# Kernel optimization log

Hardware: AMD Instinct MI355X
Metric: run time of the kernel (lower is better)

## Reference

```python
"""One inference step of a hybrid diffusion / flow-matching backbone (interleaved short-conv / chunked-gMLP / MLA trunk, context as an un-noised prefix).

Inputs:
  x_prompt  (BATCH, SEQ, D_MODEL)          context tokens of new requests (group i)
  x_sample  (DEC_BATCH, DEC_SEQ, D_MODEL)  noisy latent tokens, flattened GRID_W-wide grid (group ii)
  cache_ckv (DEC_BATCH, N_MLA_LAYERS, PAST_LEN, KV_RANK)  cached normalised compressed context KV latents
  cache_kpe (DEC_BATCH, N_MLA_LAYERS, PAST_LEN, QK_ROPE)  cached decoupled context keys (un-rotated: context has no position)
  c         (DEC_BATCH, D_MODEL)  conditioning vectors of the latent requests
  c_ctx     (D_MODEL,)            learned constant conditioning vector of context tokens
  followed by the weights.
Output tuple (y_prompt, y_sample, new_ckv, new_kpe):
  y_prompt (BATCH, SEQ, D_MODEL)
  y_sample (DEC_BATCH, DEC_SEQ, D_MODEL)
  new_ckv  (BATCH, N_MLA_LAYERS, SEQ, KV_RANK)
  new_kpe  (BATCH, N_MLA_LAYERS, SEQ, QK_ROPE)
Layer i uses token mixer i % 3 (0: short gated conv, 1: chunked gMLP, 2: multi-head latent attention), followed by a squared-ReLU MLP.
"""
import jax, jax.numpy as jnp
from jax import lax

D_MODEL = 2048
BATCH = 32
SEQ = 256
DEPTH = 4
DEC_BATCH = 4
DEC_SEQ = 2048
PAST_LEN = 512

GRID_W = 64
N_MIXERS = 3
N_CONV_LAYERS = (DEPTH + 2) // 3
N_GMLP_LAYERS = (DEPTH + 1) // 3
N_MLA_LAYERS = DEPTH // 3
CONV_WIDTH = 3
CHUNK = 128
GMLP_WIDTH = D_MODEL
GMLP_GROUPS = 16
GMLP_GROUP_DIM = GMLP_WIDTH // GMLP_GROUPS
N_HEADS = 16
QK_NOPE = 128
QK_ROPE = 64
V_DIM = 128
Q_RANK = 512
KV_RANK = 512
ROPE_THETA = 10000.0
D_FF = 4 * D_MODEL
N_MOD = 6
EPS = 1e-6
Q_BLOCK = 128


def rms_norm(x, g):
    x32 = x.astype(jnp.float32)
    y = x32 * lax.rsqrt(jnp.mean(x32 * x32, axis=-1, keepdims=True) + EPS)
    return (y * g.astype(jnp.float32)).astype(x.dtype)


def modulate(h, shift, scale):
    return h * (1 + scale) + shift


def short_conv_mixer(h, w_in, w_conv, w_out):
    L = h.shape[1]
    bg, cg, hv = jnp.split(h @ w_in, 3, axis=-1)
    pad = CONV_WIDTH // 2
    zp = jnp.pad(cg * hv, ((0, 0), (pad, CONV_WIDTH - 1 - pad), (0, 0)))
    conv = sum(zp[:, k:k + L] * w_conv[k] for k in range(CONV_WIDTH))
    return (bg * conv) @ w_out


def chunk_gmlp_mixer(h, w_in, g_v, w_s, b_s, w_out):
    Bn, L, _ = h.shape
    u, v = jnp.split(h @ w_in, 2, axis=-1)
    v = rms_norm(v, g_v).reshape(Bn, L // CHUNK, CHUNK, GMLP_GROUPS, GMLP_GROUP_DIM)
    v = jnp.einsum('gpq,bnqgd->bnpgd', w_s, v) + b_s.T[:, :, None]
    return (u * v.reshape(Bn, L, GMLP_WIDTH)) @ w_out


def rope_tables(L):
    n_rows = L // GRID_W
    rows = jnp.broadcast_to(jnp.arange(n_rows)[:, None], (n_rows, GRID_W)).reshape(-1)
    cols = jnp.broadcast_to(jnp.arange(GRID_W)[None, :], (n_rows, GRID_W)).reshape(-1)
    nf = QK_ROPE // 4
    inv = 1.0 / (ROPE_THETA ** (jnp.arange(nf, dtype=jnp.float32) / nf))
    ang_r = rows.astype(jnp.float32)[:, None] * inv
    ang_c = cols.astype(jnp.float32)[:, None] * inv
    return (jnp.cos(ang_r), jnp.sin(ang_r), jnp.cos(ang_c), jnp.sin(ang_c))


def rotate(x, cos, sin):
    x1, x2 = jnp.split(x, 2, axis=-1)
    return jnp.concatenate([x1 * cos - x2 * sin, x1 * sin + x2 * cos], axis=-1)


def apply_rope_2d(x, tables):
    cr, sr, cc, sc = [t.reshape((t.shape[0],) + (1,) * (x.ndim - 3) + (t.shape[1],)).astype(x.dtype) for t in tables]
    xr, xc = jnp.split(x, 2, axis=-1)
    return jnp.concatenate([rotate(xr, cr, sr), rotate(xc, cc, sc)], axis=-1)


def mla_project(h, w_q_a, g_q, w_q_b, w_kv_a, g_kv):
    Bn, L, _ = h.shape
    q = (rms_norm(h @ w_q_a, g_q) @ w_q_b).reshape(Bn, L, N_HEADS, QK_NOPE + QK_ROPE)
    kv = h @ w_kv_a
    ckv = rms_norm(kv[..., :KV_RANK], g_kv)
    kpe = kv[..., KV_RANK:]
    return q[..., :QK_NOPE], q[..., QK_NOPE:], ckv, kpe


def mla_attend(q_nope, q_pe, ckv, kpe, w_kv_b, w_o):
    Bn, Lq = q_nope.shape[:2]
    Lk = ckv.shape[1]
    kv = (ckv @ w_kv_b).reshape(Bn, Lk, N_HEADS, QK_NOPE + V_DIM)
    k_nope, v = kv[..., :QK_NOPE], kv[..., QK_NOPE:]
    nb = Lq // Q_BLOCK
    scale = (QK_NOPE + QK_ROPE) ** -0.5

    def to_blocks(t):
        return jnp.moveaxis(t.reshape((Bn, nb, Q_BLOCK) + t.shape[2:]), 1, 0)

    def block(args):
        qn, qp = args
        s = jnp.einsum('bqhd,bkhd->bhqk', qn, k_nope) + jnp.einsum('bqhr,bkr->bhqk', qp, kpe)
        p = jax.nn.softmax(s.astype(jnp.float32) * scale, axis=-1).astype(v.dtype)
        return jnp.einsum('bhqk,bkhd->bqhd', p, v)

    o = lax.map(block, (to_blocks(q_nope), to_blocks(q_pe)))
    o = jnp.moveaxis(o, 0, 1).reshape(Bn, Lq, N_HEADS * V_DIM)
    return o @ w_o


def sq_relu_mlp(h, w1, w2):
    return jnp.square(jax.nn.relu(h @ w1)) @ w2


def setup_inputs(seed: int = 0) -> dict:
    key = jax.random.key(seed)
    ks = iter(jax.random.split(key, 32))

    def nrm(shape, scale=1.0):
        return jax.random.normal(next(ks), shape, jnp.float32) * scale

    D = D_MODEL
    return {
        'x_prompt': nrm((BATCH, SEQ, D)),
        'x_sample': nrm((DEC_BATCH, DEC_SEQ, D)),
        'cache_ckv': nrm((DEC_BATCH, N_MLA_LAYERS, PAST_LEN, KV_RANK)),
        'cache_kpe': nrm((DEC_BATCH, N_MLA_LAYERS, PAST_LEN, QK_ROPE)),
        'c': nrm((DEC_BATCH, D)),
        'c_ctx': nrm((D,)),
        'ada_w': nrm((DEPTH, D, N_MOD * D), 0.5 * D ** -0.5),
        'ada_b': nrm((DEPTH, N_MOD * D), 0.02),
        'norm1': 1.0 + nrm((DEPTH, D), 0.02),
        'norm2': 1.0 + nrm((DEPTH, D), 0.02),
        'conv_w_in': nrm((N_CONV_LAYERS, D, 3 * D), D ** -0.5),
        'conv_w': nrm((N_CONV_LAYERS, CONV_WIDTH, D), 0.5),
        'conv_w_out': nrm((N_CONV_LAYERS, D, D), D ** -0.5),
        'gmlp_w_in': nrm((N_GMLP_LAYERS, D, 2 * GMLP_WIDTH), D ** -0.5),
        'gmlp_g_v': 1.0 + nrm((N_GMLP_LAYERS, GMLP_WIDTH), 0.02),
        'gmlp_w_s': nrm((N_GMLP_LAYERS, GMLP_GROUPS, CHUNK, CHUNK), CHUNK ** -0.5),
        'gmlp_b_s': 1.0 + nrm((N_GMLP_LAYERS, GMLP_GROUPS, CHUNK), 0.1),
        'gmlp_w_out': nrm((N_GMLP_LAYERS, GMLP_WIDTH, D), GMLP_WIDTH ** -0.5),
        'mla_w_q_a': nrm((N_MLA_LAYERS, D, Q_RANK), D ** -0.5),
        'mla_g_q': 1.0 + nrm((N_MLA_LAYERS, Q_RANK), 0.02),
        'mla_w_q_b': nrm((N_MLA_LAYERS, Q_RANK, N_HEADS * (QK_NOPE + QK_ROPE)), Q_RANK ** -0.5),
        'mla_w_kv_a': nrm((N_MLA_LAYERS, D, KV_RANK + QK_ROPE), D ** -0.5),
        'mla_g_kv': 1.0 + nrm((N_MLA_LAYERS, KV_RANK), 0.02),
        'mla_w_kv_b': nrm((N_MLA_LAYERS, KV_RANK, N_HEADS * (QK_NOPE + V_DIM)), KV_RANK ** -0.5),
        'mla_w_o': nrm((N_MLA_LAYERS, N_HEADS * V_DIM, D), (N_HEADS * V_DIM) ** -0.5),
        'mlp_w1': nrm((DEPTH, D, D_FF), D ** -0.5),
        'mlp_w2': nrm((DEPTH, D_FF, D), 0.7 * D_FF ** -0.5),
        'final_norm': 1.0 + nrm((D,), 0.02),
    }


def reference(x_prompt, x_sample, cache_ckv, cache_kpe, c, c_ctx, ada_w, ada_b, norm1, norm2,
              conv_w_in, conv_w, conv_w_out, gmlp_w_in, gmlp_g_v, gmlp_w_s, gmlp_b_s, gmlp_w_out,
              mla_w_q_a, mla_g_q, mla_w_q_b, mla_w_kv_a, mla_g_kv, mla_w_kv_b, mla_w_o,
              mlp_w1, mlp_w2, final_norm):
    rope = rope_tables(x_sample.shape[1])
    xp, xs = x_prompt, x_sample
    new_ckv, new_kpe = [], []
    for i in range(DEPTH):
        mod_p = (jax.nn.silu(c_ctx) @ ada_w[i] + ada_b[i])[None, None, :]
        mod_s = (jax.nn.silu(c) @ ada_w[i] + ada_b[i])[:, None, :]
        sh1p, sc1p, g1p, sh2p, sc2p, g2p = jnp.split(mod_p, N_MOD, axis=-1)
        sh1s, sc1s, g1s, sh2s, sc2s, g2s = jnp.split(mod_s, N_MOD, axis=-1)
        hp = modulate(rms_norm(xp, norm1[i]), sh1p, sc1p)
        hs = modulate(rms_norm(xs, norm1[i]), sh1s, sc1s)
        kind, j = i % N_MIXERS, i // N_MIXERS
        if kind == 0:
            yp = short_conv_mixer(hp, conv_w_in[j], conv_w[j], conv_w_out[j])
            ys = short_conv_mixer(hs, conv_w_in[j], conv_w[j], conv_w_out[j])
        elif kind == 1:
            yp = chunk_gmlp_mixer(hp, gmlp_w_in[j], gmlp_g_v[j], gmlp_w_s[j], gmlp_b_s[j], gmlp_w_out[j])
            ys = chunk_gmlp_mixer(hs, gmlp_w_in[j], gmlp_g_v[j], gmlp_w_s[j], gmlp_b_s[j], gmlp_w_out[j])
        else:
            qn_p, qp_p, ckv_p, kpe_p = mla_project(hp, mla_w_q_a[j], mla_g_q[j], mla_w_q_b[j], mla_w_kv_a[j], mla_g_kv[j])
            yp = mla_attend(qn_p, qp_p, ckv_p, kpe_p, mla_w_kv_b[j], mla_w_o[j])
            new_ckv.append(ckv_p)
            new_kpe.append(kpe_p)
            qn_s, qp_s, ckv_s, kpe_s = mla_project(hs, mla_w_q_a[j], mla_g_q[j], mla_w_q_b[j], mla_w_kv_a[j], mla_g_kv[j])
            qp_s = apply_rope_2d(qp_s, rope)
            kpe_s = apply_rope_2d(kpe_s, rope)
            ckv_all = jnp.concatenate([cache_ckv[:, j], ckv_s], axis=1)
            kpe_all = jnp.concatenate([cache_kpe[:, j], kpe_s], axis=1)
            ys = mla_attend(qn_s, qp_s, ckv_all, kpe_all, mla_w_kv_b[j], mla_w_o[j])
        xp = xp + g1p * yp
        xs = xs + g1s * ys
        hp = modulate(rms_norm(xp, norm2[i]), sh2p, sc2p)
        hs = modulate(rms_norm(xs, norm2[i]), sh2s, sc2s)
        xp = xp + g2p * sq_relu_mlp(hp, mlp_w1[i], mlp_w2[i])
        xs = xs + g2s * sq_relu_mlp(hs, mlp_w1[i], mlp_w2[i])
    y_prompt = rms_norm(xp, final_norm)
    y_sample = rms_norm(xs, final_norm)
    return (y_prompt, y_sample, jnp.stack(new_ckv, axis=1), jnp.stack(new_kpe, axis=1))
```

## Files before the change

kernel.hip:

```cpp
#include <hip/hip_runtime.h>
#include <cstdio>
#include <cstdint>
namespace pg8 {
#define PG8_LAS __attribute__((address_space(3)))
typedef unsigned short bf16_t;
typedef short bf16x8 __attribute__((ext_vector_type(8)));
typedef float f32x4 __attribute__((ext_vector_type(4)));
typedef unsigned u32x4 __attribute__((ext_vector_type(4)));
constexpr int BM = 256, BK = 64, HALF = 128, HTB = HALF * BK * 2  , STAGE_BYTES = 8 * HTB, NXCD = 8, WGM = 8;

__host__ __device__ __forceinline__ int lds_byte(int r, int c) { const int st = (r >> 4) * 2 + (c >> 5), rr = r & 15, cc = c & 31, ob = rr * 64 + cc * 2; return st * 1024 + (ob ^ (((ob >> 9) & 1) << 5)); }
__host__ __device__ __forceinline__ void stage_rc(int b, int& R, int& C) { const int st = b / 1024, sb = b % 1024, swz = sb ^ (((sb >> 9) & 1) << 5); R = (st >> 1) * 16 + swz / 64; C = (st & 1) * 32 + (swz % 64) / 2; }
__host__ __device__ __forceinline__ int perm32(int rho) { const int n = rho >> 4, i = rho & 15; return 8 * (i >> 2) + 4 * n + (i & 3); }

struct Unit { int pm, pn; };
struct Gemm { const bf16_t* A; const bf16_t* Bt; int M, N, K, krep; };

struct StaticOrder {
    int nM, nN, nwg, G, c;
    __host__ __device__ void init(int M, int N, int G_, int c_) { nM = M / BM; nN = N / BM; nwg = nM * nN; G = G_; c = c_; }
    __host__ __device__ bool next(int i, Unit& u) const {
        const long L = (long)i * G + c; if (L >= nwg) return false;
        int wgid = (int)L; { const int q = nwg / NXCD, r = nwg % NXCD, xcd = wgid % NXCD, off = wgid / NXCD; wgid = (xcd < r ? xcd * (q + 1) : r * (q + 1) + (xcd - r) * q) + off; }
        const int nig = WGM * nN, gid = wgid / nig, fm = gid * WGM, gsz = (nM - fm) < WGM ? (nM - fm) : WGM;
// ... 14 lines not shown
    }
    __device__ __forceinline__ void a_ready(const Unit&) const {}
    __device__ __forceinline__ void done(const Unit&) const {}
};
#ifndef EPI_NT
#define EPI_NT 0
#endif
#ifndef EPI_REP
#define EPI_REP 1
#endif
__device__ __forceinline__ unsigned cvt_pk_bf16(float lo, float hi) { unsigned r; asm volatile("v_cvt_pk_bf16_f32 %0, %1, %2" : "=v"(r) : "v"(lo), "v"(hi)); return r; }
__device__ __forceinline__ int cond_of_tile(int pm) { return pm < 32 ? 0 : 1 + ((pm - 32) >> 3); }

struct EpiBf16 {
    static constexpr bool PERM = true, AFTER_DRAIN = false;
    bf16_t* O; int ldc; int act; float scale;
    __device__ __forceinline__ void operator()(const f32x4 (&acc)[2][2][4][2], const Unit& u, int wr, int wc, int fr, int fq) const {
        const int row0 = u.pm * BM + wr * 64 + fr, col0 = u.pn * BM + wc * 32 + 8 * fq;
        const f32x4 z4 = (f32x4){0.f, 0.f, 0.f, 0.f};
        for (int erep = 0; erep < (act ? EPI_REP : 1); ++erep) {
        asm volatile("" ::: "memory");
#pragma unroll
        for (int ai = 0; ai < 2; ++ai)
#pragma unroll
            for (int m = 0; m < 4; ++m) { bf16_t* rowp = O + (size_t)(row0 + ai * HALF + m * 16) * ldc + col0;
#pragma unroll
                for (int bj = 0; bj < 2; ++bj) { f32x4 v0 = acc[ai][bj][m][0] * scale, v1 = acc[ai][bj][m][1] * scale;
                    if (act) { v0 = __builtin_elementwise_max(v0, z4); v1 = __builtin_elementwise_max(v1, z4); v0 = v0 * v0; v1 = v1 * v1; }
                    u32x4 w; w.x = cvt_pk_bf16(v0[0], v0[1]); w.y = cvt_pk_bf16(v0[2], v0[3]); w.z = cvt_pk_bf16(v1[0], v1[1]); w.w = cvt_pk_bf16(v1[2], v1[3]);
                    if (EPI_NT) __builtin_nontemporal_store(w, (u32x4*)(rowp + bj * HALF)); else *(u32x4*)(rowp + bj * HALF) = w; } }
        }
    }
};
struct EpiRes {
// ... 533 lines not shown
__device__ __forceinline__ Ptrs make_ptrs() {
    const __attribute__((address_space(4))) Args* ap = (const __attribute__((address_space(4))) Args*)__builtin_amdgcn_kernarg_segment_ptr();
    asm volatile("" : "+s"(ap));
    Ptrs P;
    P.xp = ap->in[0]; P.xs = ap->in[1]; P.cache_ckv = ap->in[2]; P.cache_kpe = ap->in[3]; P.c = ap->in[4]; P.c_ctx = ap->in[5]; P.ada_w = ap->in[6]; P.ada_b = ap->in[7];
    P.norm1 = ap->in[8]; P.norm2 = ap->in[9]; P.conv_w_in = ap->in[10]; P.conv_w = ap->in[11]; P.conv_w_out = ap->in[12]; P.gmlp_w_in = ap->in[13]; P.gmlp_g_v = ap->in[14];
    P.gmlp_w_s = ap->in[15]; P.gmlp_b_s = ap->in[16]; P.gmlp_w_out = ap->in[17]; P.mla_w_q_a = ap->in[18]; P.mla_g_q = ap->in[19]; P.mla_w_q_b = ap->in[20]; P.mla_w_kv_a = ap->in[21];
    P.mla_g_kv = ap->in[22]; P.mla_w_kv_b = ap->in[23]; P.mla_w_o = ap->in[24]; P.mlp_w1 = ap->in[25]; P.mlp_w2 = ap->in[26]; P.final_norm = ap->in[27];
    P.out = ap->out; P.ws = ap->ws;
    return P;
}
struct Ctx { int tid, lane, wave, G, bx, gw, NGW; };
__device__ __forceinline__ Ctx make_ctx() {
    int t = threadIdx.x; asm volatile("" : "+v"(t));
    int b = blockIdx.x; asm volatile("" : "+s"(b));
    Ctx C; C.tid = t; C.lane = t & 63; C.wave = __builtin_amdgcn_readfirstlane(t >> 6); C.G = gridDim.x; C.bx = b;
    const int vcu = (C.G % 8 == 0) ? (b % 8) * (C.G / 8) + b / 8 : b;
    C.gw = vcu * NWAVES + C.wave; C.NGW = C.G * NWAVES;
    return C;
}

__device__ __forceinline__ void p0_transpose_item(const float* W, int K, int N, bf16* WT, int row_off, LAS float* scr, int item, int lane) {
    const int nblk = N / 32, kb = item / nblk, nb = item - kb * nblk, k0 = 64 * kb, n0 = 32 * nb;
    const int lk = lane >> 3, ln = (lane & 7) * 4;
    f32x4 v[8];
#pragma unroll
    for (int i = 0; i < 8; ++i) v[i] = *(const f32x4*)(W + (size_t)(k0 + 8 * i + lk) * N + n0 + ln);
#pragma unroll
    for (int i = 0; i < 8; ++i) { LAS float* d = scr + (8 * i + lk) * 33 + ln; d[0] = v[i][0]; d[1] = v[i][1]; d[2] = v[i][2]; d[3] = v[i][3]; }
    LDS_WAIT(); asm volatile("" ::: "memory");
    const int c = lane & 7;
#pragma unroll
    for (int j = 0; j < 4; ++j) { const int n = (lane >> 3) + 8 * j; const LAS float* s = scr + (8 * c) * 33 + n;
        v4u o; o.x = pk2(s[0 * 33], s[1 * 33]); o.y = pk2(s[2 * 33], s[3 * 33]); o.z = pk2(s[4 * 33], s[5 * 33]); o.w = pk2(s[6 * 33], s[7 * 33]);
        *(v4u*)(WT + (size_t)(row_off + n0 + n) * K + k0 + 8 * c) = o; }
    LDS_WAIT(); asm volatile("" ::: "memory");
}


__device__ __forceinline__ void p0a_phase(LAS unsigned char* lds) {
    const Ctx C = make_ctx(); const Ptrs P = make_ptrs(); const int gw = C.gw, NGW = C.NGW, tid = C.tid, wave = C.wave, lane = C.lane;
    LAS float* silu = (LAS float*)lds;
    for (int i = tid; i < 5 * DM; i += NWAVES * 64) { const int cd = i >> 11, k = i & (DM - 1); const float x = cd == 0 ? P.c_ctx[k] : P.c[(cd - 1) * DM + k]; silu[i] = x / (1.f + expf(-x)); }
    __syncthreads();
    LAS float* scr = (LAS float*)(lds + 40960 + wave * 8448);
    float* modp = (float*)(P.ws + WS_MODP);
    for (int it = gw; it < N_P0; it += NGW) {
        if (it < N_MOD) {
            const int L = it / (N_MOD / NLAYER), rem = it - L * (N_MOD / NLAYER), jb = rem / KS_MOD, ks = rem - jb * KS_MOD;
            const float* W = P.ada_w + ((size_t)L * DM + (size_t)ks * 128) * MODROW + jb * 256 + lane * 4;
// ... 12 lines not shown
            continue; }
        int r = it - N_MOD;
        if (r < N_TR) {
            const float* W; int K, N, ro = 0; size_t dst;
            if (r < 2 * I_CIN) { const int l = r / I_CIN; r -= l * I_CIN; W = P.conv_w_in + (size_t)l * DM * 6144; K = DM; N = 6144; dst = WS_CIN + (size_t)l * 6144 * DM * 2; }
            else if ((r -= 2 * I_CIN) < 2 * I_SQ) { const int l = r / I_SQ; r -= l * I_SQ; W = P.conv_w_out + (size_t)l * DM * DM; K = DM; N = DM; dst = WS_COUT + (size_t)l * DM * DM * 2; }
            else if ((r -= 2 * I_SQ) < I_GIN) { W = P.gmlp_w_in; K = DM; N = 4096; dst = WS_GIN; }
            else if ((r -= I_GIN) < I_SQ) { W = P.gmlp_w_out; K = DM; N = DM; dst = WS_GOUT; }
            else if ((r -= I_SQ) < I_QA) { W = P.mla_w_q_a; K = DM; N = 512; dst = WS_MLA_A; }
            else if ((r -= I_QA) < I_KVA) { W = P.mla_w_kv_a; K = DM; N = 576; dst = WS_MLA_A; ro = 512; }
            else if ((r -= I_KVA) < I_QB) { W = P.mla_w_q_b; K = 512; N = 3072; dst = WS_QB; }
            else if ((r -= I_QB) < I_KVB) { W = P.mla_w_kv_b; K = 512; N = 4096; dst = WS_KVB; }
            else if ((r -= I_KVB) < I_SQ) { W = P.mla_w_o; K = DM; N = DM; dst = WS_WO; }
            else if ((r -= I_SQ) < 4 * I_W1) { const int l = r / I_W1; r -= l * I_W1; W = P.mlp_w1 + (size_t)l * DM * DFF; K = DM; N = DFF; dst = WS_W1 + (size_t)l * DFF * DM * 2; }
            else { r -= 4 * I_W1; const int l = r / I_W2; r -= l * I_W2; W = P.mlp_w2 + (size_t)l * DFF * DM; K = DFF; N = DM; dst = WS_W2 + (size_t)l * DM * DFF * 2; }
            p0_transpose_item(W, K, N, (bf16*)(P.ws + dst), ro, scr, r, lane);
            continue; }
        r -= N_TR;
        if (r < N_WSI) { const float* s = P.gmlp_w_s + (size_t)r * 512 + lane * 8; const f32x4 a = *(const f32x4*)s, b = *(const f32x4*)(s + 4);
            v4u o; o.x = pk2(a[0], a[1]); o.y = pk2(a[2], a[3]); o.z = pk2(b[0], b[1]); o.w = pk2(b[2], b[3]); *(v4u*)((bf16*)(P.ws + WS_WS) + (size_t)r * 512 + lane * 8) = o; continue; }
        r -= N_WSI;
        { v4u z; z.x = 0u; z.y = 0u; z.z = 0u; z.w = 0u; *(v4u*)((bf16*)(P.ws + WS_MLA_A) + (size_t)1088 * DM + (size_t)r * 512 + lane * 8) = z; }
    }
    __syncthreads();
}

__device__ __forceinline__ void sincos_d(double a, double& sn, double& cs) {
    const double k = rint(a * 0.63661977236758134308); double r = fma(-k, 1.57079632679489655800, a); r = fma(-k, 6.12323399573676603587e-17, r);
    const double r2 = r * r;
    const double s = r * (1.0 + r2 * (-1.0 / 6 + r2 * (1.0 / 120 + r2 * (-1.0 / 5040 + r2 * (1.0 / 362880 + r2 * (-1.0 / 39916800 + r2 * (1.0 / 6227020800.0 + r2 * (-1.0 / 1307674368000.0))))))));
    const double c = 1.0 + r2 * (-0.5 + r2 * (1.0 / 24 + r2 * (-1.0 / 720 + r2 * (1.0 / 40320 + r2 * (-1.0 / 3628800 + r2 * (1.0 / 479001600 + r2 * (-1.0 / 87178291200.0 + r2 * (1.0 / 20922789888000.0))))))));
// ... 83 lines not shown
        for (int j = 0; j < 4; ++j) {
            v[j][0] = (f32x4){__uint_as_float(o[j].x << 16), __uint_as_float(o[j].x & 0xffff0000u), __uint_as_float(o[j].y << 16), __uint_as_float(o[j].y & 0xffff0000u)};
            v[j][1] = (f32x4){__uint_as_float(o[j].z << 16), __uint_as_float(o[j].z & 0xffff0000u), __uint_as_float(o[j].w << 16), __uint_as_float(o[j].w & 0xffff0000u)};
#pragma unroll
            for (int h = 0; h < 2; ++h) ss += (v[j][h][0] * v[j][h][0] + v[j][h][1] * v[j][h][1]) + (v[j][h][2] * v[j][h][2] + v[j][h][3] * v[j][h][3]); }
        const float rstd = 1.0f / sqrtf(wave_sum(ss) * (1.f / DM) + EPS);
        float* yo = P.out + OUT_Y + (size_t)row * DM + lane * 8;
#pragma unroll
        for (int j = 0; j < 4; ++j) { *(f32x4*)(yo + 512 * j) = v[j][0] * rstd * wv[j][0]; *(f32x4*)(yo + 512 * j + 4) = v[j][1] * rstd * wv[j][1]; }
    }
}

__device__ __forceinline__ void conv_elem_phase(int jl) {
    const Ctx C = make_ctx(); const Ptrs P = make_ptrs(); const int gw = C.gw, NGW = C.NGW, lane = C.lane;
    const bf16* U = (const bf16*)(P.ws + WS_BIG); bf16* A2 = (bf16*)(P.ws + WS_A2); const float* cw = P.conv_w + (size_t)jl * 3 * DM;
    for (int item = gw; item < (NTOK / 16) * 4; item += NGW) {
        const int s = item >> 2, cb = item & 3, r0 = s * 16, c = cb * 512 + lane * 8;
        const int seqlen = r0 < NPROMPT ? 256 : SEQ_S, t0 = r0 & (seqlen - 1);
        float w0[8], w1[8], w2[8], zp[8], zc[8], zn[8];
#pragma unroll
        for (int e = 0; e < 8; ++e) { w0[e] = cw[c + e]; w1[e] = cw[DM + c + e]; w2[e] = cw[2 * DM + c + e]; }
#define CONV_Z(dst, row) do { const bf16* up = U + (size_t)(row) * 6144 + c; const bf16x8 cg = *(const bf16x8*)(up + DM), hv = *(const bf16x8*)(up + 2 * DM); \
        _Pragma("unroll") for (int e = 0; e < 8; ++e) dst[e] = bf2f(cg[e]) * bf2f(hv[e]); } while (0)
        if (t0 == 0) {
#pragma unroll
            for (int e = 0; e < 8; ++e) zp[e] = 0.f; }
        else CONV_Z(zp, r0 - 1);
        CONV_Z(zc, r0);
#pragma unroll 4
        for (int rr = 0; rr < 16; ++rr) { const int r = r0 + rr;
            if (t0 + rr == seqlen - 1) {
#pragma unroll
                for (int e = 0; e < 8; ++e) zn[e] = 0.f; }
            else CONV_Z(zn, r + 1);
            const bf16x8 bg = *(const bf16x8*)(U + (size_t)r * 6144 + c);
            float a[8];
#pragma unroll
            for (int e = 0; e < 8; ++e) { a[e] = bf2f(bg[e]) * (w0[e] * zp[e] + w1[e] * zc[e] + w2[e] * zn[e]); zp[e] = zc[e]; zc[e] = zn[e]; }
            v4u o; o.x = pk2(a[0], a[1]); o.y = pk2(a[2], a[3]); o.z = pk2(a[4], a[5]); o.w = pk2(a[6], a[7]);
            *(v4u*)(A2 + (size_t)r * DM + c) = o; }
#undef CONV_Z
    }
}

__device__ __forceinline__ void gmlp_spatial_phase(LAS unsigned char* lds) {
    const Ctx C = make_ctx(); const Ptrs P = make_ptrs(); const int G = C.G, c = C.bx;
    const int tid = C.tid, wid = tid >> 6, lane = tid & 63, r32 = lane & 31, hi = lane >> 5;
    const bf16* UV = (const bf16*)(P.ws + WS_BIG); bf16* A2 = (bf16*)(P.ws + WS_A2); const bf16* WSb = (const bf16*)(P.ws + WS_WS);
    LAS float* rs = (LAS float*)(lds + 65536);
    for (int u = c; u < 256; u += G) {
        const int n = u >> 1, hh = u & 1, R0 = n * 128;
        for (int qq = 0; qq < 16; ++qq) { const int q = wid * 16 + qq; const bf16* vr = UV + (size_t)(R0 + q) * 4096 + DM + lane * 8; float ss = 0.f;
#pragma unroll
            for (int j = 0; j < 4; ++j) { const bf16x8 x = *(const bf16x8*)(vr + 512 * j);
#pragma unroll
                for (int e = 0; e < 8; ++e) { const float f = bf2f(x[e]); ss += f * f; } }
            ss = wave_sum(ss); if (lane == 0) rs[q] = 1.0f / sqrtf(ss * (1.f / DM) + EPS); }
        __syncthreads();
        const int sr = tid >> 4, sc = (tid & 15) * 8, mi = wid & 3, dh = wid >> 2;
        for (int gi = 0; gi < 8; ++gi) { const int g = hh * 8 + gi, c0 = g * 128; LAS unsigned char* Vb = lds + (gi & 1) * 32768;
            const f32x4 ga = *(const f32x4*)(P.gmlp_g_v + c0 + sc), gb = *(const f32x4*)(P.gmlp_g_v + c0 + sc + 4);
#pragma unroll
            for (int i = 0; i < 4; ++i) { const int q = sr + 32 * i; const bf16x8 x = *(const bf16x8*)(UV + (size_t)(R0 + q) * 4096 + DM + c0 + sc); const float r = rs[q];
                v4u o; o.x = pk2(bf2f(x[0]) * r * ga[0], bf2f(x[1]) * r * ga[1]); o.y = pk2(bf2f(x[2]) * r * ga[2], bf2f(x[3]) * r * ga[3]);
                o.z = pk2(bf2f(x[4]) * r * gb[0], bf2f(x[5]) * r * gb[1]); o.w = pk2(bf2f(x[6]) * r * gb[2], bf2f(x[7]) * r * gb[3]);
                *(LAS v4u*)(Vb + (q >> 6) * 16384 + att::v_st(q & 63, sc)) = o; }
            __syncthreads();
            bf16x8 pa[2][4];
#pragma unroll
            for (int t = 0; t < 2; ++t)
#pragma unroll
                for (int s = 0; s < 4; ++s) pa[t][s] = *(const bf16x8*)(WSb + ((size_t)g * 128 + 32 * mi + r32) * 128 + 64 * t + 16 * s + 8 * hi);
            att::f32x16 od0 = {}, od1 = {};
#pragma unroll
            for (int t = 0; t < 2; ++t) { const int vb = (int)(unsigned)(size_t)Vb + t * 16384 + dh * 1024 + att::v_rd_base(lane);
                att::pv_one<0>(od0, vb, pa[t][0], pa[t][1], pa[t][2], pa[t][3]); att::pv_one<1>(od1, vb, pa[t][0], pa[t][1], pa[t][2], pa[t][3]); }
#pragma unroll
            for (int r = 0; r < 16; ++r) { const int p = 32 * mi + att::crow(r, hi); const float bias = P.gmlp_b_s[g * 128 + p]; const size_t row = (size_t)(R0 + p);
#pragma unroll
                for (int e = 0; e < 2; ++e) { const int col = c0 + 32 * (2 * dh + e) + r32; const float val = (e ? od1[r] : od0[r]) + bias;
                    const float uval = bf2f((short)UV[row * 4096 + col]); A2[row * DM + col] = (bf16)f2bf(uval * val); } }
        }
        __syncthreads();
    }
}

__device__ __forceinline__ void mla_thin_phase() {
    const Ctx C = make_ctx(); const Ptrs P = make_ptrs(); const int gw = C.gw, NGW = C.NGW, lane = C.lane;
    const bf16* ABF = (const bf16*)(P.ws + WS_ABF); bf16* QAN = (bf16*)(P.ws + WS_QAN); bf16* CKV = (bf16*)(P.ws + WS_CKV); bf16* KPE = (bf16*)(P.ws + WS_KPE); const float* rope = (const float*)(P.ws + WS_ROPE);
    const f32x4 gq0 = *(const f32x4*)(P.mla_g_q + lane * 8), gq1 = *(const f32x4*)(P.mla_g_q + lane * 8 + 4), gk0 = *(const f32x4*)(P.mla_g_kv + lane * 8), gk1 = *(const f32x4*)(P.mla_g_kv + lane * 8 + 4);
    for (int item = gw; item < NKVROWS; item += NGW) {
        if (item < NTOK) { const int row = item; const bf16* base = ABF + (size_t)row * 1280;
            const int dst = row < NPROMPT ? row : NPROMPT + ((row - NPROMPT) >> 11) * LKS + PAST + ((row - NPROMPT) & (SEQ_S - 1));
            { const bf16x8 x = *(const bf16x8*)(base + lane * 8); float f[8], ss = 0.f;
#pragma unroll
              for (int e = 0; e < 8; ++e) { f[e] = bf2f(x[e]); ss += f[e] * f[e]; }
// ... 25 lines not shown
}

__device__ __forceinline__ void attn_phase(LAS unsigned char* lds) {
    const Ctx C = make_ctx(); const Ptrs P = make_ptrs(); const int G = C.G, c = C.bx;
    const bf16* Q = (const bf16*)(P.ws + WS_Q); const bf16* KV = (const bf16*)(P.ws + WS_KV); const bf16* KPE = (const bf16*)(P.ws + WS_KPE); bf16* O = (bf16*)(P.ws + WS_A2); const float* rope = (const float*)(P.ws + WS_ROPE);
    for (int id = c; id < 1024; id += G) {
        int h, qrow0, kvrow0, nkeys, rp, t0;
        if (id < 512) { const int x = id & 7, y = id >> 3, qb = y & 7, bh = x + 8 * (y >> 3), b = bh >> 4; h = bh & 15;
            qrow0 = NPROMPT + b * SEQ_S + qb * 256; kvrow0 = NPROMPT + b * LKS; nkeys = LKS; rp = 1; t0 = qb * 256; }
        else { const int i2 = id - 512, b = i2 >> 4; h = i2 & 15; qrow0 = b * 256; kvrow0 = b * 256; nkeys = 256; rp = 0; t0 = 0; }
        att::attn_unit(lds, Q + (size_t)qrow0 * att::LDQ + h * 192, KV + (size_t)kvrow0 * att::LDKV + h * 256, KPE + (size_t)kvrow0 * 64,
                       O + (size_t)qrow0 * att::LDO + h * 128, nkeys, rp, t0, rope);
    }
}

#ifndef MLP_SPLIT
#define MLP_SPLIT 1
#endif
#ifndef GEMM_ALIGN
#define GEMM_ALIGN 1
#endif
#ifndef GEMM_SP2
#define GEMM_SP2 1
#endif
#ifndef KREP_G1
#define KREP_G1 1
#endif
#ifndef KREP_G2
#define KREP_G2 1
#endif
// ... 73 lines not shown
    if (EN_P0 && PH(0)) {
_Pragma("unroll 1") for (int rep = 0; rep < REP_P0; ++rep) { p0a_phase(lds); SEAM(); } }
    if (EN_P0 && PH(1)) {
_Pragma("unroll 1") for (int rep = 0; rep < REP_P0; ++rep) { p0b_phase(); SEAM(); } }

    for (int L = 0; L < NLAYER; ++L) {
        const int kind = L % 3, jl = L / 3, pb = 2 + 9 * L;
        if (EN_NORM && PH(pb + 0)) {
_Pragma("unroll 1") for (int rep = 0; rep < REP_NORM; ++rep) { norm_phase(L, 0, L == 0); SEAM(); } }
        if (EN_G1 && PH(pb + 1)) {
_Pragma("unroll 1") for (int rep = 0; rep < REP_G1; ++rep) {
            const Ctx C = make_ctx(); const Ptrs P = make_ptrs(); unsigned char* ws = P.ws; const int G = C.G, bx = C.bx; const float* modf = (const float*)(ws + WS_MODF); (void)modf;
            const bf16* Bt = kind == 0 ? (const bf16*)(ws + WS_CIN) + (size_t)jl * 6144 * DM : kind == 1 ? (const bf16*)(ws + WS_GIN) : (const bf16*)(ws + WS_MLA_A);
            const int N = kind == 0 ? 6144 : kind == 1 ? 4096 : 1280;
            pg8::Gemm g{(const bf16*)(ws + WS_H), Bt, NTOK, N, DM, KREP_G1}; pg8::StaticOrder S; S.init(NTOK, N, G, bx);
            pg8::EpiBf16 E{(bf16*)(ws + WS_BIG), N, 0, 1.0f / KREP_G1};
            pg8::gemm_phase<pg8::EpiBf16, pg8::StaticOrder, GEMM_ALIGN, GEMM_SP2>(lds + RING_OFF, g, S, E);
            SEAM(); } }
        if (EN_THIN && PH(pb + 2)) {
_Pragma("unroll 1") for (int rep = 0; rep < REP_THIN; ++rep) {
            if (kind == 0) conv_elem_phase(jl);
            else if (kind == 1) gmlp_spatial_phase(lds + RING_OFF);
            else mla_thin_phase();
            SEAM(); } }
        if (kind == 2) {
            if (EN_QKV && PH(pb + 3)) {
_Pragma("unroll 1") for (int rep = 0; rep < REP_QKV; ++rep) {
                const Ctx C = make_ctx(); const Ptrs P = make_ptrs(); unsigned char* ws = P.ws; const int G = C.G, bx = C.bx; const float* modf = (const float*)(ws + WS_MODF); (void)modf;
                { pg8::Gemm g{(const bf16*)(ws + WS_QAN), (const bf16*)(ws + WS_QB), NTOK, 3072, 512, 1}; pg8::StaticOrder S; S.init(NTOK, 3072, G, bx);
                  pg8::EpiBf16 E{(bf16*)(ws + WS_Q), 3072, 0, 1.0f};
                  pg8::gemm_phase<pg8::EpiBf16, pg8::StaticOrder, GEMM_ALIGN, GEMM_SP2>(lds + RING_OFF, g, S, E); }
                { pg8::Gemm g{(const bf16*)(ws + WS_CKV), (const bf16*)(ws + WS_KVB), NKVROWS, 4096, 512, 1}; pg8::StaticOrder S; S.init(NKVROWS, 4096, G, bx);
                  pg8::EpiBf16 E{(bf16*)(ws + WS_KV), 4096, 0, 1.0f};
                  pg8::gemm_phase<pg8::EpiBf16, pg8::StaticOrder, GEMM_ALIGN, GEMM_SP2>(lds + RING_OFF, g, S, E); }
                SEAM(); } }
            if (EN_ATT && PH(pb + 4)) {
_Pragma("unroll 1") for (int rep = 0; rep < REP_ATT; ++rep) { attn_phase(lds + RING_OFF); SEAM(); } }
        }
        if (EN_G2 && PH(pb + 5)) {
_Pragma("unroll 1") for (int rep = 0; rep < REP_G2; ++rep) {
            const Ctx C = make_ctx(); const Ptrs P = make_ptrs(); unsigned char* ws = P.ws; const int G = C.G, bx = C.bx; const float* modf = (const float*)(ws + WS_MODF); (void)modf;
            const bf16* Bt = kind == 0 ? (const bf16*)(ws + WS_COUT) + (size_t)jl * DM * DM : kind == 1 ? (const bf16*)(ws + WS_GOUT) : (const bf16*)(ws + WS_WO);
            pg8::Gemm g{(const bf16*)(ws + WS_A2), Bt, NTOK, DM, DM, KREP_G2}; pg8::StaticOrder S; S.init(NTOK, DM, G, bx);
            pg8::EpiRes E{(bf16*)(ws + WS_X), rep ? (const float*)(ws + WS_CTL) : modf + (size_t)L * 5 * MODROW + 2 * DM, DM, rep ? 0 : MODROW, 1.0f / KREP_G2, 0};
            pg8::gemm_phase<pg8::EpiRes, pg8::StaticOrder, GEMM_ALIGN, GEMM_SP2>(lds + RING_OFF, g, S, E);
            SEAM(); } }
        if (EN_NORM && PH(pb + 6)) {
_Pragma("unroll 1") for (int rep = 0; rep < REP_NORM; ++rep) { norm_phase(L, 1, false); SEAM(); } }
        for (int hb = 0; hb < MLP_SPLIT; ++hb) {
        if (EN_W1 && PH(pb + 7)) {
_Pragma("unroll 1") for (int rep = 0; rep < REP_W1; ++rep) {
            const Ctx C = make_ctx(); const Ptrs P = make_ptrs(); unsigned char* ws = P.ws; const int G = C.G, bx = C.bx;
            constexpr int MS = NTOK / MLP_SPLIT;
            pg8::Gemm g{(const bf16*)(ws + WS_H) + (size_t)hb * MS * DM, (const bf16*)(ws + WS_W1) + (size_t)L * DFF * DM, MS, DFF, DM, KREP_W1}; pg8::StaticOrder S; S.init(MS, DFF, G, bx);
            pg8::EpiBf16 E{(bf16*)(ws + WS_BIG), DFF, 1, 1.0f / KREP_W1};
            pg8::gemm_phase<pg8::EpiBf16, pg8::StaticOrder, GEMM_ALIGN, GEMM_SP2>(lds + RING_OFF, g, S, E);
            SEAM(); } }
        if (EN_W2 && PH(pb + 8)) {
_Pragma("unroll 1") for (int rep = 0; rep < REP_W2; ++rep) {
            const Ctx C = make_ctx(); const Ptrs P = make_ptrs(); unsigned char* ws = P.ws; const int G = C.G, bx = C.bx; const float* modf = (const float*)(ws + WS_MODF);
            constexpr int MS = NTOK / MLP_SPLIT;
            pg8::Gemm g{(const bf16*)(ws + WS_BIG), (const bf16*)(ws + WS_W2) + (size_t)L * DM * DFF, MS, DM, DFF, KREP_W2}; pg8::StaticOrder S; S.init(MS, DM, G, bx);
            pg8::EpiRes E{(bf16*)(ws + WS_X) + (size_t)hb * MS * DM, rep ? (const float*)(ws + WS_CTL) : modf + (size_t)L * 5 * MODROW + 5 * DM, DM, rep ? 0 : MODROW, 1.0f / KREP_W2, hb * (MS / 256)};
            pg8::gemm_phase<pg8::EpiRes, pg8::StaticOrder, GEMM_ALIGN, GEMM_SP2>(lds + RING_OFF, g, S, E);
            SEAM(); } }
        }
    }
    if (EN_NORM && PH(N_PHASE_IDS - 1)) final_norm_phase();
#undef PH
#undef SEAM
}

extern "C" void kernel_launch(void* const* d_in, const int* in_sizes, int n_in, void* d_out, int out_size, void* d_ws, size_t ws_size, hipStream_t stream) {
    static int grid = 0;
    if (grid == 0) {
        if (n_in != 28 || in_sizes[0] != NPROMPT * DM || (size_t)out_size != OUT_END || ws_size < WS_END) {
            fprintf(stderr, "kernel_launch: built for 28 inputs, out of %zu floats, >= %zu bytes of workspace; got n_in %d, in0 %d, out %d, ws %zu; nothing launched\n", (size_t)OUT_END, (size_t)WS_END, n_in, n_in > 0 ? in_sizes[0] : -1, out_size, ws_size); grid = -1; return; }
        int dev = 0, cus = 0, per_cu = 0;
        if (hipGetDevice(&dev) != hipSuccess || hipDeviceGetAttribute(&cus, hipDeviceAttributeMultiprocessorCount, dev) != hipSuccess) { fprintf(stderr, "kernel_launch: device query failed\n"); grid = -1; return; }
// ... 25 lines not shown
```

Measured before the change: 6.406 ms.

## Fuse conv gate product into GEMM epilogue, restage gMLP output, group-order MLP GEMMs

The conv input weight columns are permuted at transpose time so that each 256-wide output tile holding the c and v gates can multiply them in the GEMM epilogue. Only bg and c*v are stored, which narrows the conv intermediate from 6144 to 4096 columns and drops a reload and multiply in the conv element phase. The conv phase now works on 8-row items with all loads issued up front. The gMLP phase batches its RMS-norm loads and routes the spatial output through LDS so the gate multiply uses coalesced 16-byte stores. The out-projection and MLP GEMMs move to a grouped tile order with group width 4, and the grid size is pinned to a scalar register.

Measured after the change: 6.182 ms. 1.04x faster.

```diff
diff --git a/kernel.hip b/kernel.hip
--- a/kernel.hip
+++ b/kernel.hip
@@ -52,10 +52,19 @@
 
 struct EpiBf16 {
     static constexpr bool PERM = true, AFTER_DRAIN = false;
-    bf16_t* O; int ldc; int act; float scale;
+    bf16_t* O; int ldc; int act; float scale; int zf;
     __device__ __forceinline__ void operator()(const f32x4 (&acc)[2][2][4][2], const Unit& u, int wr, int wc, int fr, int fq) const {
         const int row0 = u.pm * BM + wr * 64 + fr, col0 = u.pn * BM + wc * 32 + 8 * fq;
         const f32x4 z4 = (f32x4){0.f, 0.f, 0.f, 0.f};
+        if (zf && u.pn >= 8) {
+            const int zc0 = 2048 + (u.pn - 8) * HALF + wc * 32 + 8 * fq;
+#pragma unroll
+            for (int ai = 0; ai < 2; ++ai)
+#pragma unroll
+                for (int m = 0; m < 4; ++m) { const f32x4 v0 = acc[ai][0][m][0] * acc[ai][1][m][0], v1 = acc[ai][0][m][1] * acc[ai][1][m][1];
+                    u32x4 w; w.x = cvt_pk_bf16(v0[0], v0[1]); w.y = cvt_pk_bf16(v0[2], v0[3]); w.z = cvt_pk_bf16(v1[0], v1[1]); w.w = cvt_pk_bf16(v1[2], v1[3]);
+                    *(u32x4*)(O + (size_t)(row0 + ai * HALF + m * 16) * ldc + zc0) = w; }
+            return; }
         for (int erep = 0; erep < (act ? EPI_REP : 1); ++erep) {
         asm volatile("" ::: "memory");
 #pragma unroll
@@ -619,14 +628,15 @@
 __device__ __forceinline__ Ctx make_ctx() {
     int t = threadIdx.x; asm volatile("" : "+v"(t));
     int b = blockIdx.x; asm volatile("" : "+s"(b));
-    Ctx C; C.tid = t; C.lane = t & 63; C.wave = __builtin_amdgcn_readfirstlane(t >> 6); C.G = gridDim.x; C.bx = b;
+    Ctx C; C.tid = t; C.lane = t & 63; C.wave = __builtin_amdgcn_readfirstlane(t >> 6); int g_ = gridDim.x; asm volatile("" : "+s"(g_)); C.G = g_; C.bx = b;
     const int vcu = (C.G % 8 == 0) ? (b % 8) * (C.G / 8) + b / 8 : b;
     C.gw = vcu * NWAVES + C.wave; C.NGW = C.G * NWAVES;
     return C;
 }
 
-__device__ __forceinline__ void p0_transpose_item(const float* W, int K, int N, bf16* WT, int row_off, LAS float* scr, int item, int lane) {
+__device__ __forceinline__ void p0_transpose_item(const float* W, int K, int N, bf16* WT, int row_off, LAS float* scr, int item, int lane, bool zmap = false) {
     const int nblk = N / 32, kb = item / nblk, nb = item - kb * nblk, k0 = 64 * kb, n0 = 32 * nb;
+    const int nd0 = (zmap && n0 >= 2048) ? 2048 + (((n0 - 2048) & 2047) >> 7) * 256 + ((n0 - 2048) >> 11) * 128 + (n0 & 127) : n0;
     const int lk = lane >> 3, ln = (lane & 7) * 4;
     f32x4 v[8];
 #pragma unroll
@@ -638,7 +648,7 @@
 #pragma unroll
     for (int j = 0; j < 4; ++j) { const int n = (lane >> 3) + 8 * j; const LAS float* s = scr + (8 * c) * 33 + n;
         v4u o; o.x = pk2(s[0 * 33], s[1 * 33]); o.y = pk2(s[2 * 33], s[3 * 33]); o.z = pk2(s[4 * 33], s[5 * 33]); o.w = pk2(s[6 * 33], s[7 * 33]);
-        *(v4u*)(WT + (size_t)(row_off + n0 + n) * K + k0 + 8 * c) = o; }
+        *(v4u*)(WT + (size_t)(row_off + nd0 + n) * K + k0 + 8 * c) = o; }
     LDS_WAIT(); asm volatile("" ::: "memory");
 }
 
@@ -681,7 +691,7 @@
             else if ((r -= I_KVB) < I_SQ) { W = P.mla_w_o; K = DM; N = DM; dst = WS_WO; }
             else if ((r -= I_SQ) < 4 * I_W1) { const int l = r / I_W1; r -= l * I_W1; W = P.mlp_w1 + (size_t)l * DM * DFF; K = DM; N = DFF; dst = WS_W1 + (size_t)l * DFF * DM * 2; }
             else { r -= 4 * I_W1; const int l = r / I_W2; r -= l * I_W2; W = P.mlp_w2 + (size_t)l * DFF * DM; K = DFF; N = DM; dst = WS_W2 + (size_t)l * DM * DFF * 2; }
-            p0_transpose_item(W, K, N, (bf16*)(P.ws + dst), ro, scr, r, lane);
+            p0_transpose_item(W, K, N, (bf16*)(P.ws + dst), ro, scr, r, lane, N == 6144);
             continue; }
         r -= N_TR;
         if (r < N_WSI) { const float* s = P.gmlp_w_s + (size_t)r * 512 + lane * 8; const f32x4 a = *(const f32x4*)s, b = *(const f32x4*)(s + 4);
@@ -795,32 +805,24 @@
 __device__ __forceinline__ void conv_elem_phase(int jl) {
     const Ctx C = make_ctx(); const Ptrs P = make_ptrs(); const int gw = C.gw, NGW = C.NGW, lane = C.lane;
     const bf16* U = (const bf16*)(P.ws + WS_BIG); bf16* A2 = (bf16*)(P.ws + WS_A2); const float* cw = P.conv_w + (size_t)jl * 3 * DM;
-    for (int item = gw; item < (NTOK / 16) * 4; item += NGW) {
-        const int s = item >> 2, cb = item & 3, r0 = s * 16, c = cb * 512 + lane * 8;
+    for (int item = gw; item < (NTOK / 8) * 4; item += NGW) {
+        const int s = item >> 2, cb = item & 3, r0 = s * 8, c = cb * 512 + lane * 8;
         const int seqlen = r0 < NPROMPT ? 256 : SEQ_S, t0 = r0 & (seqlen - 1);
-        float w0[8], w1[8], w2[8], zp[8], zc[8], zn[8];
+        float w0[8], w1[8], w2[8];
 #pragma unroll
         for (int e = 0; e < 8; ++e) { w0[e] = cw[c + e]; w1[e] = cw[DM + c + e]; w2[e] = cw[2 * DM + c + e]; }
-#define CONV_Z(dst, row) do { const bf16* up = U + (size_t)(row) * 6144 + c; const bf16x8 cg = *(const bf16x8*)(up + DM), hv = *(const bf16x8*)(up + 2 * DM); \
-        _Pragma("unroll") for (int e = 0; e < 8; ++e) dst[e] = bf2f(cg[e]) * bf2f(hv[e]); } while (0)
-        if (t0 == 0) {
-#pragma unroll
-            for (int e = 0; e < 8; ++e) zp[e] = 0.f; }
-        else CONV_Z(zp, r0 - 1);
-        CONV_Z(zc, r0);
-#pragma unroll 4
-        for (int rr = 0; rr < 16; ++rr) { const int r = r0 + rr;
-            if (t0 + rr == seqlen - 1) {
-#pragma unroll
-                for (int e = 0; e < 8; ++e) zn[e] = 0.f; }
-            else CONV_Z(zn, r + 1);
-            const bf16x8 bg = *(const bf16x8*)(U + (size_t)r * 6144 + c);
-            float a[8];
-#pragma unroll
-            for (int e = 0; e < 8; ++e) { a[e] = bf2f(bg[e]) * (w0[e] * zp[e] + w1[e] * zc[e] + w2[e] * zn[e]); zp[e] = zc[e]; zc[e] = zn[e]; }
+        bf16x8 zr[10], bg[8];
+        const bf16x8 zero8 = {0, 0, 0, 0, 0, 0, 0, 0};
+        zr[0] = (t0 == 0) ? zero8 : *(const bf16x8*)(U + (size_t)(r0 - 1) * 4096 + DM + c);
+#pragma unroll
+        for (int rr = 0; rr < 8; ++rr) { zr[1 + rr] = *(const bf16x8*)(U + (size_t)(r0 + rr) * 4096 + DM + c); bg[rr] = *(const bf16x8*)(U + (size_t)(r0 + rr) * 4096 + c); }
+        zr[9] = (t0 + 8 == seqlen) ? zero8 : *(const bf16x8*)(U + (size_t)(r0 + 8) * 4096 + DM + c);
+#pragma unroll
+        for (int rr = 0; rr < 8; ++rr) { float a[8];
+#pragma unroll
+            for (int e = 0; e < 8; ++e) a[e] = bf2f(bg[rr][e]) * (w0[e] * bf2f(zr[rr][e]) + w1[e] * bf2f(zr[rr + 1][e]) + w2[e] * bf2f(zr[rr + 2][e]));
             v4u o; o.x = pk2(a[0], a[1]); o.y = pk2(a[2], a[3]); o.z = pk2(a[4], a[5]); o.w = pk2(a[6], a[7]);
-            *(v4u*)(A2 + (size_t)r * DM + c) = o; }
-#undef CONV_Z
+            *(v4u*)(A2 + (size_t)(r0 + rr) * DM + c) = o; }
     }
 }
 
@@ -828,24 +830,37 @@
     const Ctx C = make_ctx(); const Ptrs P = make_ptrs(); const int G = C.G, c = C.bx;
     const int tid = C.tid, wid = tid >> 6, lane = tid & 63, r32 = lane & 31, hi = lane >> 5;
     const bf16* UV = (const bf16*)(P.ws + WS_BIG); bf16* A2 = (bf16*)(P.ws + WS_A2); const bf16* WSb = (const bf16*)(P.ws + WS_WS);
-    LAS float* rs = (LAS float*)(lds + 65536);
+    LAS float* rs = (LAS float*)(lds + 65536); LAS unsigned char* Sb = lds + 66048; constexpr int SP = 272;
     for (int u = c; u < 256; u += G) {
         const int n = u >> 1, hh = u & 1, R0 = n * 128;
-        for (int qq = 0; qq < 16; ++qq) { const int q = wid * 16 + qq; const bf16* vr = UV + (size_t)(R0 + q) * 4096 + DM + lane * 8; float ss = 0.f;
-#pragma unroll
-            for (int j = 0; j < 4; ++j) { const bf16x8 x = *(const bf16x8*)(vr + 512 * j);
-#pragma unroll
-                for (int e = 0; e < 8; ++e) { const float f = bf2f(x[e]); ss += f * f; } }
-            ss = wave_sum(ss); if (lane == 0) rs[q] = 1.0f / sqrtf(ss * (1.f / DM) + EPS); }
+        for (int qq = 0; qq < 16; qq += 4) {
+            v4u x[4][4];
+#pragma unroll
+            for (int k = 0; k < 4; ++k) { const bf16* vr = UV + (size_t)(R0 + wid * 16 + qq + k) * 4096 + DM + lane * 8;
+#pragma unroll
+                for (int j = 0; j < 4; ++j) x[k][j] = *(const v4u*)(vr + 512 * j); }
+#pragma unroll
+            for (int k = 0; k < 4; ++k) { float ss = 0.f;
+#pragma unroll
+                for (int j = 0; j < 4; ++j)
+#pragma unroll
+                    for (int e = 0; e < 4; ++e) { const float lo = __uint_as_float(x[k][j][e] << 16), hv = __uint_as_float(x[k][j][e] & 0xffff0000u); ss += lo * lo + hv * hv; }
+                ss = wave_sum(ss); if (lane == 0) rs[wid * 16 + qq + k] = 1.0f / sqrtf(ss * (1.f / DM) + EPS); } }
         __syncthreads();
         const int sr = tid >> 4, sc = (tid & 15) * 8, mi = wid & 3, dh = wid >> 2;
         for (int gi = 0; gi < 8; ++gi) { const int g = hh * 8 + gi, c0 = g * 128; LAS unsigned char* Vb = lds + (gi & 1) * 32768;
             const f32x4 ga = *(const f32x4*)(P.gmlp_g_v + c0 + sc), gb = *(const f32x4*)(P.gmlp_g_v + c0 + sc + 4);
-#pragma unroll
-            for (int i = 0; i < 4; ++i) { const int q = sr + 32 * i; const bf16x8 x = *(const bf16x8*)(UV + (size_t)(R0 + q) * 4096 + DM + c0 + sc); const float r = rs[q];
+            bf16x8 xs[4];
+#pragma unroll
+            for (int i = 0; i < 4; ++i) xs[i] = *(const bf16x8*)(UV + (size_t)(R0 + sr + 32 * i) * 4096 + DM + c0 + sc);
+#pragma unroll
+            for (int i = 0; i < 4; ++i) { const int q = sr + 32 * i; const bf16x8 x = xs[i]; const float r = rs[q];
                 v4u o; o.x = pk2(bf2f(x[0]) * r * ga[0], bf2f(x[1]) * r * ga[1]); o.y = pk2(bf2f(x[2]) * r * ga[2], bf2f(x[3]) * r * ga[3]);
                 o.z = pk2(bf2f(x[4]) * r * gb[0], bf2f(x[5]) * r * gb[1]); o.w = pk2(bf2f(x[6]) * r * gb[2], bf2f(x[7]) * r * gb[3]);
                 *(LAS v4u*)(Vb + (q >> 6) * 16384 + att::v_st(q & 63, sc)) = o; }
+            bf16x8 us[4];
+#pragma unroll
+            for (int i = 0; i < 4; ++i) us[i] = *(const bf16x8*)(UV + (size_t)(R0 + sr + 32 * i) * 4096 + c0 + sc);
             __syncthreads();
             bf16x8 pa[2][4];
 #pragma unroll
@@ -857,10 +872,15 @@
             for (int t = 0; t < 2; ++t) { const int vb = (int)(unsigned)(size_t)Vb + t * 16384 + dh * 1024 + att::v_rd_base(lane);
                 att::pv_one<0>(od0, vb, pa[t][0], pa[t][1], pa[t][2], pa[t][3]); att::pv_one<1>(od1, vb, pa[t][0], pa[t][1], pa[t][2], pa[t][3]); }
 #pragma unroll
-            for (int r = 0; r < 16; ++r) { const int p = 32 * mi + att::crow(r, hi); const float bias = P.gmlp_b_s[g * 128 + p]; const size_t row = (size_t)(R0 + p);
-#pragma unroll
-                for (int e = 0; e < 2; ++e) { const int col = c0 + 32 * (2 * dh + e) + r32; const float val = (e ? od1[r] : od0[r]) + bias;
-                    const float uval = bf2f((short)UV[row * 4096 + col]); A2[row * DM + col] = (bf16)f2bf(uval * val); } }
+            for (int r = 0; r < 16; ++r) { const int pr = 32 * mi + att::crow(r, hi); const float bias = P.gmlp_b_s[g * 128 + pr];
+                *(LAS bf16*)(Sb + pr * SP + (32 * (2 * dh) + r32) * 2) = (bf16)f2bf(od0[r] + bias);
+                *(LAS bf16*)(Sb + pr * SP + (32 * (2 * dh + 1) + r32) * 2) = (bf16)f2bf(od1[r] + bias); }
+            __syncthreads();
+#pragma unroll
+            for (int i = 0; i < 4; ++i) { const int pr = sr + 32 * i; const bf16x8 sv = *(const LAS bf16x8*)(Sb + pr * SP + sc * 2); const bf16x8 uu = us[i];
+                v4u o; o.x = pk2(bf2f(uu[0]) * bf2f(sv[0]), bf2f(uu[1]) * bf2f(sv[1])); o.y = pk2(bf2f(uu[2]) * bf2f(sv[2]), bf2f(uu[3]) * bf2f(sv[3]));
+                o.z = pk2(bf2f(uu[4]) * bf2f(sv[4]), bf2f(uu[5]) * bf2f(sv[5])); o.w = pk2(bf2f(uu[6]) * bf2f(sv[6]), bf2f(uu[7]) * bf2f(sv[7]));
+                *(v4u*)(A2 + (size_t)(R0 + pr) * DM + c0 + sc) = o; }
         }
         __syncthreads();
     }
@@ -916,6 +936,12 @@
     }
 }
 
+#ifndef W1_WGM
+#define W1_WGM 4
+#endif
+#ifndef W2_WGM
+#define W2_WGM 4
+#endif
 #ifndef MLP_SPLIT
 #define MLP_SPLIT 1
 #endif
@@ -1019,7 +1045,7 @@
             const bf16* Bt = kind == 0 ? (const bf16*)(ws + WS_CIN) + (size_t)jl * 6144 * DM : kind == 1 ? (const bf16*)(ws + WS_GIN) : (const bf16*)(ws + WS_MLA_A);
             const int N = kind == 0 ? 6144 : kind == 1 ? 4096 : 1280;
             pg8::Gemm g{(const bf16*)(ws + WS_H), Bt, NTOK, N, DM, KREP_G1}; pg8::StaticOrder S; S.init(NTOK, N, G, bx);
-            pg8::EpiBf16 E{(bf16*)(ws + WS_BIG), N, 0, 1.0f / KREP_G1};
+            pg8::EpiBf16 E{(bf16*)(ws + WS_BIG), kind == 0 ? 4096 : N, 0, 1.0f / KREP_G1, kind == 0};
             pg8::gemm_phase<pg8::EpiBf16, pg8::StaticOrder, GEMM_ALIGN, GEMM_SP2>(lds + RING_OFF, g, S, E);
             SEAM(); } }
         if (EN_THIN && PH(pb + 2)) {
@@ -1033,10 +1059,10 @@
 _Pragma("unroll 1") for (int rep = 0; rep < REP_QKV; ++rep) {
                 const Ctx C = make_ctx(); const Ptrs P = make_ptrs(); unsigned char* ws = P.ws; const int G = C.G, bx = C.bx; const float* modf = (const float*)(ws + WS_MODF); (void)modf;
                 { pg8::Gemm g{(const bf16*)(ws + WS_QAN), (const bf16*)(ws + WS_QB), NTOK, 3072, 512, 1}; pg8::StaticOrder S; S.init(NTOK, 3072, G, bx);
-                  pg8::EpiBf16 E{(bf16*)(ws + WS_Q), 3072, 0, 1.0f};
+                  pg8::EpiBf16 E{(bf16*)(ws + WS_Q), 3072, 0, 1.0f, 0};
                   pg8::gemm_phase<pg8::EpiBf16, pg8::StaticOrder, GEMM_ALIGN, GEMM_SP2>(lds + RING_OFF, g, S, E); }
                 { pg8::Gemm g{(const bf16*)(ws + WS_CKV), (const bf16*)(ws + WS_KVB), NKVROWS, 4096, 512, 1}; pg8::StaticOrder S; S.init(NKVROWS, 4096, G, bx);
-                  pg8::EpiBf16 E{(bf16*)(ws + WS_KV), 4096, 0, 1.0f};
+                  pg8::EpiBf16 E{(bf16*)(ws + WS_KV), 4096, 0, 1.0f, 0};
                   pg8::gemm_phase<pg8::EpiBf16, pg8::StaticOrder, GEMM_ALIGN, GEMM_SP2>(lds + RING_OFF, g, S, E); }
                 SEAM(); } }
             if (EN_ATT && PH(pb + 4)) {
@@ -1046,9 +1072,9 @@
 _Pragma("unroll 1") for (int rep = 0; rep < REP_G2; ++rep) {
             const Ctx C = make_ctx(); const Ptrs P = make_ptrs(); unsigned char* ws = P.ws; const int G = C.G, bx = C.bx; const float* modf = (const float*)(ws + WS_MODF); (void)modf;
             const bf16* Bt = kind == 0 ? (const bf16*)(ws + WS_COUT) + (size_t)jl * DM * DM : kind == 1 ? (const bf16*)(ws + WS_GOUT) : (const bf16*)(ws + WS_WO);
-            pg8::Gemm g{(const bf16*)(ws + WS_A2), Bt, NTOK, DM, DM, KREP_G2}; pg8::StaticOrder S; S.init(NTOK, DM, G, bx);
+            pg8::Gemm g{(const bf16*)(ws + WS_A2), Bt, NTOK, DM, DM, KREP_G2}; pg8::GroupOrder S; S.init(NTOK / 256, DM, G, bx, W2_WGM, NTOK / 256, 0, 0);
             pg8::EpiRes E{(bf16*)(ws + WS_X), rep ? (const float*)(ws + WS_CTL) : modf + (size_t)L * 5 * MODROW + 2 * DM, DM, rep ? 0 : MODROW, 1.0f / KREP_G2, 0};
-            pg8::gemm_phase<pg8::EpiRes, pg8::StaticOrder, GEMM_ALIGN, GEMM_SP2>(lds + RING_OFF, g, S, E);
+            pg8::gemm_phase<pg8::EpiRes, pg8::GroupOrder, GEMM_ALIGN, GEMM_SP2>(lds + RING_OFF, g, S, E);
             SEAM(); } }
         if (EN_NORM && PH(pb + 6)) {
 _Pragma("unroll 1") for (int rep = 0; rep < REP_NORM; ++rep) { norm_phase(L, 1, false); SEAM(); } }
@@ -1057,17 +1083,17 @@
 _Pragma("unroll 1") for (int rep = 0; rep < REP_W1; ++rep) {
             const Ctx C = make_ctx(); const Ptrs P = make_ptrs(); unsigned char* ws = P.ws; const int G = C.G, bx = C.bx;
             constexpr int MS = NTOK / MLP_SPLIT;
-            pg8::Gemm g{(const bf16*)(ws + WS_H) + (size_t)hb * MS * DM, (const bf16*)(ws + WS_W1) + (size_t)L * DFF * DM, MS, DFF, DM, KREP_W1}; pg8::StaticOrder S; S.init(MS, DFF, G, bx);
-            pg8::EpiBf16 E{(bf16*)(ws + WS_BIG), DFF, 1, 1.0f / KREP_W1};
-            pg8::gemm_phase<pg8::EpiBf16, pg8::StaticOrder, GEMM_ALIGN, GEMM_SP2>(lds + RING_OFF, g, S, E);
+            pg8::Gemm g{(const bf16*)(ws + WS_H) + (size_t)hb * MS * DM, (const bf16*)(ws + WS_W1) + (size_t)L * DFF * DM, MS, DFF, DM, KREP_W1}; pg8::GroupOrder S; S.init(MS / 256, DFF, G, bx, W1_WGM, MS / 256, 0, 0);
+            pg8::EpiBf16 E{(bf16*)(ws + WS_BIG), DFF, 1, 1.0f / KREP_W1, 0};
+            pg8::gemm_phase<pg8::EpiBf16, pg8::GroupOrder, GEMM_ALIGN, GEMM_SP2>(lds + RING_OFF, g, S, E);
             SEAM(); } }
         if (EN_W2 && PH(pb + 8)) {
 _Pragma("unroll 1") for (int rep = 0; rep < REP_W2; ++rep) {
             const Ctx C = make_ctx(); const Ptrs P = make_ptrs(); unsigned char* ws = P.ws; const int G = C.G, bx = C.bx; const float* modf = (const float*)(ws + WS_MODF);
             constexpr int MS = NTOK / MLP_SPLIT;
-            pg8::Gemm g{(const bf16*)(ws + WS_BIG), (const bf16*)(ws + WS_W2) + (size_t)L * DM * DFF, MS, DM, DFF, KREP_W2}; pg8::StaticOrder S; S.init(MS, DM, G, bx);
+            pg8::Gemm g{(const bf16*)(ws + WS_BIG), (const bf16*)(ws + WS_W2) + (size_t)L * DM * DFF, MS, DM, DFF, KREP_W2}; pg8::GroupOrder S; S.init(MS / 256, DM, G, bx, W2_WGM, MS / 256, 0, 0);
             pg8::EpiRes E{(bf16*)(ws + WS_X) + (size_t)hb * MS * DM, rep ? (const float*)(ws + WS_CTL) : modf + (size_t)L * 5 * MODROW + 5 * DM, DM, rep ? 0 : MODROW, 1.0f / KREP_W2, hb * (MS / 256)};
-            pg8::gemm_phase<pg8::EpiRes, pg8::StaticOrder, GEMM_ALIGN, GEMM_SP2>(lds + RING_OFF, g, S, E);
+            pg8::gemm_phase<pg8::EpiRes, pg8::GroupOrder, GEMM_ALIGN, GEMM_SP2>(lds + RING_OFF, g, S, E);
             SEAM(); } }
         }
     }
```
